# Kernel optimization log

Hardware: AMD Instinct MI355X
Metric: run time of the kernel (lower is better)

## Reference

```python
import jax
import jax.numpy as jnp
from jax import lax
import numpy as np

D_MODEL = 1024
BATCH = 8
SEQ = 4096
DEPTH = 2

CTX_LEN = 256
GRID_W = 64
ML_HEADS = 4
ML_DQK = 64
ML_DV = 128
ML_CHUNK = 64
MLA_HEADS = 8
MLA_Q_RANK = 384
MLA_KV_RANK = 256
MLA_NOPE = 64
MLA_ROPE = 32
MLA_V = 64
NA_HEADS = 8
NA_DH = 64
NA_WIN_R = 8
NA_WIN_C = 16
D_FF = 4 * D_MODEL
N_BRANCH = 3
ROPE_THETA = 10000.0
Q_BLOCK = 128
EPS = 1e-6
NEG_INF = -1e30
IN_SIZES = (
    ML_HEADS * ML_DQK, ML_HEADS * ML_DQK, ML_HEADS * ML_DV, ML_HEADS * ML_DV, 4 * ML_HEADS,
    MLA_Q_RANK, MLA_KV_RANK, MLA_ROPE,
    NA_HEADS * NA_DH, NA_HEADS * NA_DH, NA_HEADS * NA_DH,
    N_BRANCH * D_MODEL,
)
D_IN = sum(IN_SIZES)


def rms_norm(x, g):
    xf = x.astype(jnp.float32)
    y = xf * lax.rsqrt(jnp.mean(xf * xf, axis=-1, keepdims=True) + EPS)
    return (y * g.astype(jnp.float32)).astype(x.dtype)


def split_heads(t, n_heads):
    b, s, _ = t.shape
    return t.reshape(b, s, n_heads, -1)


def swap_ht(t):
    return t.transpose(0, 2, 1, 3)


def split_in(p):
    offsets = np.cumsum(IN_SIZES)[:-1].tolist()
    return jnp.split(p, offsets, axis=-1)


def attend(q, k, v, scale):
    s = jnp.einsum('bhqd,bhkd->bhqk', q, k).astype(jnp.float32) * scale
    p = jax.nn.softmax(s, axis=-1).astype(v.dtype)
    return jnp.einsum('bhqk,bhkd->bhqd', p, v)


def attend_blocked(q, k, v, scale):
    b, h, t, d = q.shape
    nb = t // Q_BLOCK
    qb = q.reshape(b, h, nb, Q_BLOCK, d).transpose(2, 0, 1, 3, 4)
    o = lax.map(lambda qi: attend(qi, k, v, scale), qb)
    return o.transpose(1, 2, 0, 3, 4).reshape(b, h, t, v.shape[-1])


def axial_rope_tables(t, dtype):
    nf = MLA_ROPE // 4
    inv = jnp.power(ROPE_THETA, -jnp.arange(nf, dtype=jnp.float32) / nf)
    pos = jnp.arange(t)
    ang_r = (pos // GRID_W).astype(jnp.float32)[:, None] * inv
    ang_c = (pos % GRID_W).astype(jnp.float32)[:, None] * inv
    return tuple(a[None, :, None, :].astype(dtype) for a in (jnp.cos(ang_r), jnp.sin(ang_r), jnp.cos(ang_c), jnp.sin(ang_c)))


def rotate(x, cos, sin):
    x1, x2 = jnp.split(x, 2, axis=-1)
    return jnp.concatenate([x1 * cos - x2 * sin, x2 * cos + x1 * sin], axis=-1)


def axial_rope(x, tabs):
    cos_r, sin_r, cos_c, sin_c = tabs
    half = x.shape[-1] // 2
    return jnp.concatenate([rotate(x[..., :half], cos_r, sin_r), rotate(x[..., half:], cos_c, sin_c)], axis=-1)


def mlstm_chunked(q, k, v, ig, lf, state, want_h):
    b, h, t, dk = q.shape
    nc = t // ML_CHUNK

    def chunks(a):
        return jnp.moveaxis(a.reshape(b, h, nc, ML_CHUNK, *a.shape[3:]), 2, 0)

    xs = tuple(chunks(a) for a in (q * dk ** -0.5, k, v, ig, lf))
    lower = jnp.tril(jnp.ones((ML_CHUNK, ML_CHUNK), dtype=bool))

    def step(carry, inp):
        C, n, m = carry
        qc, kc, vc, ic, fc = inp
        bcum = jnp.cumsum(fc, axis=-1)
        btot = bcum[..., -1]
        w_end = btot[..., None] - bcum + ic
        m_new = jnp.maximum(btot + m, jnp.max(w_end, axis=-1))
        a_state = jnp.exp(btot + m - m_new)
        wk = jnp.exp(w_end - m_new[..., None])
        C_new = a_state[..., None, None] * C + jnp.einsum('bhl,bhld,bhle->bhde', wk, kc, vc)
        n_new = a_state[..., None] * n + jnp.einsum('bhl,bhld->bhd', wk, kc)
        carry_new = (C_new, n_new, m_new)
        if not want_h:
            return carry_new, None
        dmat = jnp.where(lower, bcum[..., :, None] - bcum[..., None, :] + ic[..., None, :], -jnp.inf)
        inter = bcum + m[..., None]
        m_t = jnp.maximum(inter, jnp.max(dmat, axis=-1))
        a_inter = jnp.exp(inter - m_t)
        s = jnp.einsum('bhtd,bhsd->bhts', qc, kc) * jnp.exp(dmat - m_t[..., None])
        num = a_inter[..., None] * jnp.einsum('bhtd,bhde->bhte', qc, C) + jnp.einsum('bhts,bhse->bhte', s, vc)
        den = a_inter * jnp.einsum('bhtd,bhd->bht', qc, n) + jnp.sum(s, axis=-1)
        h_out = num / jnp.maximum(jnp.abs(den), jnp.exp(-m_t))[..., None]
        return carry_new, h_out

    state, hs = lax.scan(step, state, xs)
    if not want_h:
        return None, state
    return jnp.moveaxis(hs, 0, 2).reshape(b, h, t, -1), state


def mlstm_branch(lat, ctx, i_bias, f_bias, g_out, w_o, want_ctx):
    f32 = jnp.float32

    def prep(q, k, v, gates):
        b, t, _ = q.shape
        qh, kh, vh = (swap_ht(split_heads(a, ML_HEADS)).astype(f32) for a in (q, k, v))
        g = gates.astype(f32).reshape(b, t, 4, ML_HEADS).transpose(2, 0, 3, 1)
        dirs = [(g[2 * d] + i_bias[d].astype(f32)[None, :, None],
                 jax.nn.log_sigmoid(g[2 * d + 1] + f_bias[d].astype(f32)[None, :, None])) for d in range(2)]
        return qh, kh, vh, dirs

    ql, kl, vl, dl = prep(lat[0], lat[1], lat[2], lat[4])
    qc, kc, vc, dc = prep(ctx[0], ctx[1], ctx[2], ctx[4])
    b = qc.shape[0]
    zero = (jnp.zeros((b, ML_HEADS, ML_DQK, ML_DV), f32), jnp.zeros((b, ML_HEADS, ML_DQK), f32), jnp.zeros((b, ML_HEADS), f32))
    h_lat, h_ctx = [], []
    for d in range(2):
        flip = (lambda a: jnp.flip(a, axis=2)) if d == 1 else (lambda a: a)
        hc_d, st = mlstm_chunked(flip(qc), flip(kc), flip(vc), flip(dc[d][0]), flip(dc[d][1]), zero, want_ctx)
        hl_d, _ = mlstm_chunked(flip(ql), flip(kl), flip(vl), flip(dl[d][0]), flip(dl[d][1]), st, True)
        h_lat.append(flip(hl_d))
        if want_ctx:
            h_ctx.append(flip(hc_d))

    def out(hsum, o):
        bb, _, t, _ = hsum.shape
        hn = rms_norm(swap_ht(hsum), g_out.reshape(ML_HEADS, ML_DV)).reshape(bb, t, -1).astype(o.dtype)
        return (hn * jax.nn.sigmoid(o)) @ w_o

    y = out(h_lat[0] + h_lat[1], lat[3])
    yc = out(h_ctx[0] + h_ctx[1], ctx[3]) if want_ctx else None
    return y, yc


def mla_branch(lat, ctx, g_cq, w_uq, g_ckv, w_ukv, g_q, g_k, w_o, rope, want_ctx):
    scale = (MLA_NOPE + MLA_ROPE) ** -0.5

    def qkv(dq, dkv, kr, rope_tabs, need_q):
        b, t, _ = dkv.shape
        kv = (rms_norm(dkv, g_ckv) @ w_ukv).reshape(b, t, MLA_HEADS, MLA_NOPE + MLA_V)
        k_r = jnp.broadcast_to(kr[:, :, None, :], (b, t, MLA_HEADS, MLA_ROPE))
        k = rms_norm(jnp.concatenate([kv[..., :MLA_NOPE], k_r], axis=-1), g_k)
        q = None
        if need_q:
            q = rms_norm((rms_norm(dq, g_cq) @ w_uq).reshape(b, t, MLA_HEADS, MLA_NOPE + MLA_ROPE), g_q)
        if rope_tabs is not None:
            k = jnp.concatenate([k[..., :MLA_NOPE], axial_rope(k[..., MLA_NOPE:], rope_tabs)], axis=-1)
            q = jnp.concatenate([q[..., :MLA_NOPE], axial_rope(q[..., MLA_NOPE:], rope_tabs)], axis=-1)
        return (swap_ht(q) if need_q else None), swap_ht(k), swap_ht(kv[..., MLA_NOPE:])

    ql, kl, vl = qkv(*lat, rope, True)
    qc, kc, vc = qkv(*ctx, None, want_ctx)
    k_all = jnp.concatenate([kc, kl], axis=2)
    v_all = jnp.concatenate([vc, vl], axis=2)
    o = attend_blocked(ql, k_all, v_all, scale)
    b, _, t, _ = o.shape
    y = swap_ht(o).reshape(b, t, -1) @ w_o
    yc = None
    if want_ctx:
        oc = attend(qc, kc, vc, scale)
        yc = swap_ht(oc).reshape(b, oc.shape[2], -1) @ w_o
    return y, yc


def natten_branch(lat, ctx, g_q, g_k, rpb, w_o, want_ctx):
    scale = NA_DH ** -0.5
    f32 = jnp.float32

    def heads(q, k, v):
        q, k, v = (split_heads(a, NA_HEADS) for a in (q, k, v))
        return swap_ht(rms_norm(q, g_q)), swap_ht(rms_norm(k, g_k)), swap_ht(v)

    ql, kl, vl = heads(*lat)
    qc, kc, vc = heads(*ctx)
    b, h, t, dh = ql.shape
    rows = t // GRID_W
    wr = min(NA_WIN_R, rows)
    n_band = wr * GRID_W
    kg = kl.reshape(b, h, rows, GRID_W, dh)
    vg = vl.reshape(b, h, rows, GRID_W, dh)
    col = jnp.arange(GRID_W)
    cs = jnp.clip(col - NA_WIN_C // 2, 0, GRID_W - NA_WIN_C)
    col_ok = (col[None, :] >= cs[:, None]) & (col[None, :] < cs[:, None] + NA_WIN_C)
    dc_idx = jnp.clip(col[None, :] - col[:, None] + NA_WIN_C - 1, 0, 2 * NA_WIN_C - 2)

    def one_row(args):
        r, q_row = args
        rs = jnp.clip(r - wr // 2, 0, rows - wr)
        k_band = lax.dynamic_slice_in_dim(kg, rs, wr, axis=2)
        v_band = lax.dynamic_slice_in_dim(vg, rs, wr, axis=2)
        dr_idx = rs + jnp.arange(wr) - r + NA_WIN_R - 1
        bias = rpb[:, dr_idx[None, :, None], dc_idx[:, None, :]].astype(f32)
        s_win = jnp.einsum('bhqd,bhrkd->bhqrk', q_row, k_band).astype(f32) * scale + bias
        s_win = jnp.where(col_ok[:, None, :], s_win, NEG_INF)
        s_ctx = jnp.einsum('bhqd,bhcd->bhqc', q_row, kc).astype(f32) * scale
        p = jax.nn.softmax(jnp.concatenate([s_win.reshape(b, h, GRID_W, n_band), s_ctx], axis=-1), axis=-1).astype(vl.dtype)
        return (jnp.einsum('bhqn,bhnd->bhqd', p[..., :n_band], v_band.reshape(b, h, n_band, dh))
                + jnp.einsum('bhqc,bhcd->bhqd', p[..., n_band:], vc))

    o = lax.map(one_row, (jnp.arange(rows), jnp.moveaxis(ql.reshape(b, h, rows, GRID_W, dh), 2, 0)))
    y = o.transpose(1, 0, 3, 2, 4).reshape(b, t, h * dh) @ w_o
    yc = None
    if want_ctx:
        oc = attend(qc, kc, vc, scale)
        yc = swap_ht(oc).reshape(b, oc.shape[2], -1) @ w_o
    return y, yc


def merge(y_a, y_b, y_c, gate_pre, w_out):
    g = jax.nn.sigmoid(gate_pre.astype(jnp.float32)).astype(y_a.dtype)
    g_a, g_b, g_c = jnp.split(g, N_BRANCH, axis=-1)
    return (g_a * y_a + g_b * y_b + g_c * y_c) @ w_out


def token_mixer(h, hc, rope, want_ctx, w_in, ml_i_bias, ml_f_bias, ml_g_out, ml_w_o,
                mla_g_cq, mla_w_uq, mla_g_ckv, mla_w_ukv, mla_g_q, mla_g_k, mla_w_o,
                na_g_q, na_g_k, na_rpb, na_w_o, w_out):
    p = split_in(h @ w_in)
    pc = split_in(hc @ w_in)
    y_a, yc_a = mlstm_branch(p[0:5], pc[0:5], ml_i_bias, ml_f_bias, ml_g_out, ml_w_o, want_ctx)
    y_b, yc_b = mla_branch(p[5:8], pc[5:8], mla_g_cq, mla_w_uq, mla_g_ckv, mla_w_ukv, mla_g_q, mla_g_k, mla_w_o, rope, want_ctx)
    y_c, yc_c = natten_branch(p[8:11], pc[8:11], na_g_q, na_g_k, na_rpb, na_w_o, want_ctx)
    y = merge(y_a, y_b, y_c, p[11], w_out)
    yc = merge(yc_a, yc_b, yc_c, pc[11], w_out) if want_ctx else None
    return y, yc


def sqrelu_mlp(h, w1, w2):
    return jnp.square(jax.nn.relu(h @ w1)) @ w2
# ... rest of the reference not shown
```

## Files before the change

kernel.hip:

```cpp
#include <hip/hip_runtime.h>
#include <hip/hip_cooperative_groups.h>
#include <cstdio>
#include <cstdint>
namespace cg = cooperative_groups;

#define DI __device__ __forceinline__
#define LAS __attribute__((address_space(3)))
typedef unsigned short bf16_t;
typedef short bf16x8 __attribute__((ext_vector_type(8)));
typedef float f32x4 __attribute__((ext_vector_type(4)));
typedef float f32x16 __attribute__((ext_vector_type(16)));
typedef float f32x2_t __attribute__((ext_vector_type(2)));
typedef __bf16 bf16x2_t __attribute__((ext_vector_type(2)));
typedef unsigned u32x4 __attribute__((ext_vector_type(4)));
typedef unsigned u32x2 __attribute__((ext_vector_type(2)));

constexpr int D = 1024, NBATCH = 8, SEQ = 4096, CTXL = 256, DFF = 4096, DEPTH = 2;
constexpr int GB = 4, NGROUP = 2;
constexpr int MG_LAT = GB * SEQ, MG_CTX = GB * CTXL, MG = MG_LAT + MG_CTX;
constexpr int M_LAT = NBATCH * SEQ, M_CTX = NBATCH * CTXL, M_ALL = M_LAT + M_CTX;
constexpr int D_IN = 6832, NP = 6912;
constexpr int TALL = CTXL + SEQ;
constexpr int PC_MLQ = 0, PC_MLK = 256, PC_MLV = 512, PC_MLO = 1024, PC_NAQ = 1536, PC_NAK = 2048, PC_NAV = 2560,
              PC_DQ = 3072, PC_DKV = 3456, PC_KR = 3712, PC_GT = 3744, PC_MG = 3840;
constexpr int PC_AMLA = 3072, PC_Z = 2048;
constexpr int TW = 1792;
constexpr float EPS = 1e-6f;
constexpr float LOG2E = 1.4426950408889634f;

constexpr size_t MiB = 1u << 20;
constexpr size_t WS_CTL = 0, WS_ROPE = 512 * 1024, WS_MOD = 1 * MiB, WS_W = 2 * MiB, W_LAYER = 36 * MiB;
constexpr size_t WO_IN = 0, WO_MLWO = 13 * MiB + 512 * 1024, WO_MLAWO = WO_MLWO + 1 * MiB, WO_NAWO = WO_MLAWO + 1 * MiB, WO_UQ = WO_NAWO + 1 * MiB, WO_UKV = WO_UQ + 576 * 1024,
                 WO_WOUT = WO_UKV + 768 * 1024, WO_FF1 = WO_WOUT + 2 * MiB, WO_FF2 = WO_FF1 + 8 * MiB;
static_assert(WO_FF2 + 8 * MiB <= W_LAYER, "weights");
constexpr size_t WS_XCTX = 74 * MiB, WS_QC = 82 * MiB, WS_REG = 84 * MiB;
constexpr size_t WS_H = WS_REG, WS_P = 118 * MiB, WS_Q = 348 * MiB, WS_K = 372 * MiB, WS_V = 398 * MiB, WS_HD0 = 415 * MiB, WS_HD1 = 432 * MiB, WS_T = 415 * MiB;
constexpr size_t WS_ANA = 450 * MiB;
constexpr size_t WS_H2 = WS_REG, WS_U = 152 * MiB;
constexpr size_t WS_END = 511 * MiB;
static_assert(WS_P + (size_t)MG * NP * 2 <= WS_Q && WS_T + (size_t)MG * TW * 2 <= WS_END && WS_U + (size_t)M_ALL * DFF * 2 <= WS_END, "ws map");

constexpr int LDS_BYTES = 147456;

DI unsigned pk2(float lo, float hi) { f32x2_t v = {lo, hi}; bf16x2_t b = __builtin_convertvector(v, bf16x2_t); return __builtin_bit_cast(unsigned, b); }
DI bf16_t f2bf(float f) { return (bf16_t)(pk2(f, 0.f) & 0xffffu); }
DI float bf2f(bf16_t v) { return __uint_as_float(((unsigned)v) << 16); }
DI float bflo(unsigned w) { return __uint_as_float(w << 16); }
DI float bfhi(unsigned w) { return __uint_as_float(w & 0xffff0000u); }
template <int CTRL> DI float dpp_f(float v) { return __int_as_float(__builtin_amdgcn_update_dpp(0, __float_as_int(v), CTRL, 0xF, 0xF, true)); }
DI float sum4(float v) { v += dpp_f<0xB1>(v); v += dpp_f<0x4E>(v); return v; }
DI float sum8(float v) { v = sum4(v); v += dpp_f<0x141>(v); return v; }
DI float sum16(float v) { v = sum8(v); v += dpp_f<0x140>(v); return v; }
DI float wave_sum(float v) {
    v = sum16(v);
    const int iv = __float_as_int(v);
    return (__int_as_float(__builtin_amdgcn_readlane(iv, 0)) + __int_as_float(__builtin_amdgcn_readlane(iv, 16))) + (__int_as_float(__builtin_amdgcn_readlane(iv, 32)) + __int_as_float(__builtin_amdgcn_readlane(iv, 48)));
}
DI float shx(float v, int lane, int m) { return __int_as_float(__builtin_amdgcn_ds_bpermute((lane ^ m) << 2, __float_as_int(v))); }
DI float shu(float v, int lane, int d) { return __int_as_float(__builtin_amdgcn_ds_bpermute(((lane - d) & 63) << 2, __float_as_int(v))); }
DI float rdl63(float v) { return __int_as_float(__builtin_amdgcn_readlane(__float_as_int(v), 63)); }
DI float sigmoidf_(float x) { return __builtin_amdgcn_rcpf(1.f + __expf(-x)); }

namespace pg8 {
constexpr int BM = 256, BK = 64, HALF = 128, HTB = HALF * BK * 2, NXCD = 8, WGM = 8;
DI int lds_byte(int r, int c) { const int st = (r >> 4) * 2 + (c >> 5), rr = r & 15, cc = c & 31, ob = rr * 64 + cc * 2; return st * 1024 + (ob ^ (((ob >> 9) & 1) << 5)); }
DI void stage_rc(int b, int& R, int& C) { const int st = b / 1024, sb = b % 1024, swz = sb ^ (((sb >> 9) & 1) << 5); R = (st >> 1) * 16 + swz / 64; C = (st & 1) * 32 + (swz % 64) / 2; }
DI int perm32(int rho) { const int n = rho >> 4, i = rho & 15; return 8 * (i >> 2) + 4 * n + (i & 3); }
struct Unit { int pm, pn, br; };
struct Gemm { const bf16_t* A; int lda; const bf16_t* Bt; int M, N, K; int a1 = 0, a2 = 0; int bbr = 0; };
struct StaticOrder {
    int nM, nN, nwg, G, c;
    DI void init(int M, int N, int G_, int c_) { nM = M / BM; nN = N / BM; nwg = nM * nN; G = G_; c = c_; }
    DI bool next(int i, Unit& u) const {
        const long L = (long)i * G + c; if (L >= nwg) return false;
        int wgid = (int)L; { const int q = nwg / NXCD, r = nwg % NXCD, xcd = wgid % NXCD, off = wgid / NXCD; wgid = (xcd < r ? xcd * (q + 1) : r * (q + 1) + (xcd - r) * q) + off; }
        const int nig = WGM * nN, gid = wgid / nig, fm = gid * WGM, gsz = (nM - fm) < WGM ? (nM - fm) : WGM;
        u.pm = fm + ((wgid % nig) % gsz); u.pn = (wgid % nig) / gsz; u.br = 0; return true;
    }
    DI bool keep(const Unit&) const { return false; }
};
struct CtxSkipOrder {
    StaticOrder T; int G, c;
    DI void init(int G_, int c_) { T.init(MG_LAT, NP, G_, c_); G = G_; c = c_; }
    DI bool next(int i, Unit& u) const {
        const int L = i * G + c;
        if (L < 64 * 27) return T.next(i, u);
        const int x = L - 64 * 27; if (x >= 36) return false;
        const int q = x / 9, k = x - 9 * q;
        u.pm = 64 + q; u.pn = (k < 3) ? 1 + k : (k < 7 ? 5 + k : 6 + k); u.br = 0; return true;
    }
    DI bool keep(const Unit&) const { return false; }
};
struct SplitOrder {
    StaticOrder T; int split;
    DI void init(int M, int N, int G_, int c_, int split_) { T.init(M, N, G_, c_); split = split_; }
    DI bool next(int i, Unit& u) const { if (!T.next(i, u)) return false; u.br = (u.pn >= split) ? 1 : 0; return true; }
    DI bool keep(const Unit&) const { return false; }
};
struct MergeOrder {
    StaticOrder T;
    DI void init(int M, int N, int G_, int c_) { T.init(M, N, G_, c_); }
    DI bool next(int i, Unit& u) const { const int t = i / 3; if (!T.next(t, u)) return false; u.br = i - 3 * t; return true; }
    DI bool keep(const Unit& u) const { return u.br < 2; }
};
#define PG8_ABASE(u) ((const char*)g.A + (size_t)(u).pm * tstepA + (size_t)((u).br == 0 ? 0 : ((u).br == 1 ? g.a1 : g.a2)) * 2)
#define PG8_BBASE(u) ((const char*)g.Bt + (size_t)(u).pn * tstepB + (size_t)(u).br * g.bbr * 2)
template <class Epi, class Sched>
DI void gemm_phase(LAS unsigned char* lds, const Gemm g, const Sched& S, const Epi& E) {
    int tid = threadIdx.x; asm volatile("" : "+v"(tid));
    const int wid = __builtin_amdgcn_readfirstlane(tid >> 6), lane = tid & 63, wr = wid >> 2, wc = wid & 3, fr = lane & 15, fq = lane >> 4;
    const int K = g.K, nt = K / BK, lda = g.lda;
    unsigned voffA[2], voffB[2];
#pragma unroll
    for (int i = 0; i < 2; ++i) { int R, C; stage_rc(tid * 16 + i * 8192, R, C); const int Rb = (R & ~31) + perm32(R & 31);
        voffA[i] = (unsigned)(R * lda + C) * 2u; voffB[i] = (unsigned)(Rb * K + C) * 2u; }
    const size_t kstep = (size_t)(BK * 2);
    const size_t hstepA = (size_t)HALF * lda * 2, hstepB = (size_t)HALF * K * 2;
    const size_t tstepA = 2 * hstepA, tstepB = 2 * hstepB;
    const unsigned ldsw = (unsigned)wid * 1024u;
    const int aoff = lds_byte(wr * 64 + fr, fq * 8), boff = lds_byte(wc * 32 + fr, fq * 8);
#define PG8_SA(b, h) (((b) * 2 + (h)) * HTB)
#define PG8_SB(b, h) ((4 + (b) * 2 + (h)) * HTB)
#define PG8_STAGE(bufoff, gbase, voff) do { _Pragma("unroll") for (int _i = 0; _i < 2; ++_i) \
        __builtin_amdgcn_global_load_lds((const unsigned*)((const char*)(gbase) + (voff)[_i]), (LAS unsigned*)(lds + (bufoff) + ldsw + _i * 8192), 16, 0, 0); } while (0)
#define PG8_LDA(dst, b, h) do { _Pragma("unroll") for (int m = 0; m < 4; ++m) _Pragma("unroll") for (int k = 0; k < 2; ++k) dst[m][k] = *(const LAS bf16x8*)(lds + PG8_SA(b, h) + aoff + m * 2048 + k * 1024); } while (0)
#define PG8_LDB(dst, b, h) do { _Pragma("unroll") for (int n = 0; n < 2; ++n) _Pragma("unroll") for (int k = 0; k < 2; ++k) dst[n][k] = *(const LAS bf16x8*)(lds + PG8_SB(b, h) + boff + n * 2048 + k * 1024); } while (0)
#define PG8_MMA(ai, bj, At, Bt) do { __builtin_amdgcn_s_setprio(1); _Pragma("unroll") for (int m = 0; m < 4; ++m) _Pragma("unroll") for (int n = 0; n < 2; ++n) _Pragma("unroll") for (int k = 0; k < 2; ++k) \
        acc[ai][bj][m][n] = __builtin_amdgcn_mfma_f32_16x16x32_bf16(Bt[n][k], At[m][k], acc[ai][bj][m][n], 0, 0, 0); __builtin_amdgcn_s_setprio(0); } while (0)
#define PG8_WAIT_V(n) asm volatile("s_waitcnt vmcnt(" #n ")" ::: "memory")
#define PG8_WAIT_L(n) asm volatile("s_waitcnt lgkmcnt(" #n ")" ::: "memory")
#define PG8_BAR __builtin_amdgcn_s_barrier()
#define PG8_SCHED __builtin_amdgcn_sched_barrier(0)
    Unit cur, nxt; int ui = 0;
    if (!S.next(0, cur)) return;
    f32x4 acc[2][2][4][2];
#pragma unroll
    for (int a = 0; a < 2; ++a)
#pragma unroll
        for (int b = 0; b < 2; ++b)
#pragma unroll
            for (int m = 0; m < 4; ++m)
#pragma unroll
                for (int n = 0; n < 2; ++n) acc[a][b][m][n] = (f32x4){0.f, 0.f, 0.f, 0.f};
    bf16x8 At[4][2], B0[2][2], B1[2][2];
    const char* cA = PG8_ABASE(cur); const char* cB = PG8_BBASE(cur);
    PG8_STAGE(PG8_SB(0, 0), cB, voffB); PG8_STAGE(PG8_SB(0, 1), cB + hstepB, voffB); PG8_STAGE(PG8_SA(0, 0), cA, voffA); PG8_STAGE(PG8_SA(0, 1), cA + hstepA, voffA);
    if (wr == 1) PG8_BAR;
    PG8_WAIT_V(2); PG8_BAR;
    PG8_STAGE(PG8_SB(1, 0), cB + kstep, voffB); PG8_STAGE(PG8_SA(1, 0), cA + kstep, voffA); PG8_STAGE(PG8_SB(1, 1), cB + hstepB + kstep, voffB);
    PG8_WAIT_V(6); PG8_BAR;
    for (;;) {
        const bool has_next = S.next(ui + 1, nxt);
        const char* nA = has_next ? PG8_ABASE(nxt) : cA; const char* nB = has_next ? PG8_BBASE(nxt) : cB;
        for (int t = 0; t < nt; t += 2) {
            const bool last = (t == nt - 2);
            const char* a1 = cA + (size_t)(t + 1) * kstep;
            const char* a2 = last ? nA : cA + (size_t)(t + 2) * kstep; const char* b2 = last ? nB : cB + (size_t)(t + 2) * kstep;
            const char* a3 = a2 + kstep; const char* b3 = b2 + kstep;
            PG8_LDB(B0, 0, 0); PG8_LDB(B1, 0, 1); PG8_SCHED; PG8_LDA(At, 0, 0); PG8_STAGE(PG8_SA(1, 1), a1 + hstepA, voffA);
            PG8_WAIT_V(8); PG8_WAIT_L(0); PG8_BAR; PG8_MMA(0, 0, At, B0); PG8_MMA(0, 1, At, B1); PG8_BAR; PG8_SCHED;
            PG8_LDA(At, 0, 1); PG8_STAGE(PG8_SB(0, 0), b2, voffB); PG8_STAGE(PG8_SB(0, 1), b2 + hstepB, voffB); PG8_STAGE(PG8_SA(0, 0), a2, voffA);
            PG8_WAIT_V(8); PG8_WAIT_L(0); PG8_BAR; PG8_MMA(1, 0, At, B0); PG8_MMA(1, 1, At, B1); PG8_BAR; PG8_SCHED;
            PG8_LDB(B0, 1, 0); PG8_LDB(B1, 1, 1); PG8_SCHED; PG8_LDA(At, 1, 0); PG8_STAGE(PG8_SA(0, 1), a2 + hstepA, voffA);
            PG8_WAIT_V(8); PG8_WAIT_L(0); PG8_BAR; PG8_MMA(0, 0, At, B0); PG8_MMA(0, 1, At, B1); PG8_BAR; PG8_SCHED;
            PG8_LDA(At, 1, 1); PG8_STAGE(PG8_SB(1, 0), b3, voffB); PG8_STAGE(PG8_SB(1, 1), b3 + hstepB, voffB); PG8_STAGE(PG8_SA(1, 0), a3, voffA);
            PG8_WAIT_V(8); PG8_WAIT_L(0); PG8_BAR; PG8_MMA(1, 0, At, B0); PG8_MMA(1, 1, At, B1); PG8_BAR; PG8_SCHED;
        }
        if (wr == 0) PG8_BAR;
        { int t2 = threadIdx.x; asm volatile("" : "+v"(t2)); E(acc, cur, wr, wc, t2 & 15, (t2 & 63) >> 4); }
        if (!has_next) break;
// ... 43 lines not shown
};
struct EpiMerge {
    bf16_t* P;
    DI void operator()(f32x4 (&acc)[2][2][4][2], const Unit& u, int wr, int wc, int fr, int fq) const {
        const int row0 = u.pm * BM + wr * 64 + fr, col0 = u.pn * BM + wc * 32 + 8 * fq;
        const int gc = PC_MG + u.br * D;
#pragma unroll
        for (int ai = 0; ai < 2; ++ai)
#pragma unroll
            for (int m = 0; m < 4; ++m) { bf16_t* rowp = P + (size_t)(row0 + ai * HALF + m * 16) * NP;
#pragma unroll
                for (int bj = 0; bj < 2; ++bj) { const int c = col0 + bj * HALF;
                    const u32x4 ga = *(const u32x4*)(rowp + gc + c);
                    float xa[8]; xa[0] = bflo(ga.x); xa[1] = bfhi(ga.x); xa[2] = bflo(ga.y); xa[3] = bfhi(ga.y); xa[4] = bflo(ga.z); xa[5] = bfhi(ga.z); xa[6] = bflo(ga.w); xa[7] = bfhi(ga.w);
                    f32x4& v0 = acc[ai][bj][m][0]; f32x4& v1 = acc[ai][bj][m][1];
                    if (u.br < 2) {
                        const u32x4 gb = *(const u32x4*)(rowp + gc + D + c);
                        float xb[8]; xb[0] = bflo(gb.x); xb[1] = bfhi(gb.x); xb[2] = bflo(gb.y); xb[3] = bfhi(gb.y); xb[4] = bflo(gb.z); xb[5] = bfhi(gb.z); xb[6] = bflo(gb.w); xb[7] = bfhi(gb.w);
#pragma unroll
                        for (int j = 0; j < 4; ++j) { v0[j] *= (1.f + __expf(-xb[j])) * __builtin_amdgcn_rcpf(1.f + __expf(-xa[j])); v1[j] *= (1.f + __expf(-xb[4 + j])) * __builtin_amdgcn_rcpf(1.f + __expf(-xa[4 + j])); }
                    } else {
                        u32x4 w; w.x = pk2(v0[0] * sigmoidf_(xa[0]), v0[1] * sigmoidf_(xa[1])); w.y = pk2(v0[2] * sigmoidf_(xa[2]), v0[3] * sigmoidf_(xa[3]));
                        w.z = pk2(v1[0] * sigmoidf_(xa[4]), v1[1] * sigmoidf_(xa[5])); w.w = pk2(v1[2] * sigmoidf_(xa[6]), v1[3] * sigmoidf_(xa[7]));
                        *(u32x4*)(rowp + PC_Z + c) = w;
                    } } }
    }
};
struct EpiRes {
    const float* src_lat; const float* src_ctx; float* dst_lat; float* dst_ctx; const float* modl; int goff; int nlat, latoff, ctxoff;
    DI void operator()(const f32x4 (&acc)[2][2][4][2], const Unit& u, int wr, int wc, int fr, int fq) const {
        const int row0 = u.pm * BM + wr * 64 + fr, col0 = u.pn * BM + wc * 32 + 8 * fq;
        const int trow = u.pm * BM;
        const bool lat = trow < nlat;
        const int b = lat ? (latoff + trow) / SEQ : NBATCH;
        const float* gate = modl + (size_t)b * 6 * D + goff;
        const float* sb = lat ? src_lat + (long)latoff * D : src_ctx + ((long)ctxoff - nlat) * D;
        float* db = lat ? dst_lat + (long)latoff * D : dst_ctx + ((long)ctxoff - nlat) * D;
        f32x4 gv[2][2];
#pragma unroll
        for (int bj = 0; bj < 2; ++bj)
#pragma unroll
            for (int n = 0; n < 2; ++n) gv[bj][n] = *(const f32x4*)(gate + col0 + bj * HALF + 4 * n);
#pragma unroll
        for (int ai = 0; ai < 2; ++ai)
#pragma unroll
            for (int m = 0; m < 4; ++m) { const size_t ro = (size_t)(row0 + ai * HALF + m * 16) * D + col0;
#pragma unroll
                for (int bj = 0; bj < 2; ++bj)
#pragma unroll
                    for (int n = 0; n < 2; ++n) { const f32x4 s = *(const f32x4*)(sb + ro + bj * HALF + 4 * n);
                        *(f32x4*)(db + ro + bj * HALF + 4 * n) = s + gv[bj][n] * acc[ai][bj][m][n]; } }
    }
};
}


#define XB_TMO      128
#define XB_XCNT(j)  (256  + 64 * (j))
#define XB_XSUB(j)  (1280 + 64 * (j))
#define XB_XGEN(j)  (2304 + 64 * (j))
#define XB_TOP      3328
#define XB_TOPGEN   3392
#define XCD_BAR_WORDS 3456
#define XB_SPIN_CAP (1u << 22)
DI unsigned xb_ld(unsigned* p)              { return __hip_atomic_load(p, __ATOMIC_RELAXED, __HIP_MEMORY_SCOPE_AGENT); }
DI unsigned xb_add(unsigned* p, unsigned v) { return __hip_atomic_fetch_add(p, v, __ATOMIC_RELAXED, __HIP_MEMORY_SCOPE_AGENT); }
DI unsigned xb_xcc_id() { return (unsigned)__builtin_amdgcn_s_getreg((3 << 11) | 20) & 0xFu; }
#define XB_SPIN(cond, bar) do { unsigned _sp = 0; while (cond) { \
    if ((++_sp & 255u) == 0u) { if (xb_ld(&(bar)[XB_TMO])) break; if (_sp > XB_SPIN_CAP) { atomicAdd(&(bar)[XB_TMO], 1u); break; } } } } while (0)
struct XcdBarrier { unsigned* bar; unsigned x; volatile LAS unsigned* st; };
DI XcdBarrier xcd_barrier_post(unsigned* bar, volatile LAS unsigned* st) {
    XcdBarrier b; b.bar = bar; b.x = xb_xcc_id(); b.st = st;
    if (threadIdx.x == 0) (void)xb_add(&bar[XB_XCNT(b.x)], 1u);
    return b;
}
DI void xcd_barrier_complete(unsigned* bar, unsigned x, unsigned& nloc, unsigned& nx) {
    const unsigned G = gridDim.x * gridDim.y * gridDim.z;
    unsigned sum, cnt, mine, sp = 0u;
    for (;;) {
        sum = 0u; cnt = 0u; mine = 0u;
#pragma unroll
        for (unsigned j = 0; j < 16; ++j) { const unsigned c = xb_ld(&bar[XB_XCNT(j)]); sum += c; cnt += (c > 0u) ? 1u : 0u; mine = (j == x) ? c : mine; }
        if (sum == G) break;
        __builtin_amdgcn_s_sleep(1);
        if ((++sp & 255u) == 0u) { if (xb_ld(&bar[XB_TMO])) break; if (sp > XB_SPIN_CAP) { atomicAdd(&bar[XB_TMO], 1u); break; } }
    }
    nloc = mine > 0u ? mine : 1u; nx = cnt > 0u ? cnt : 1u;
}
DI void xcd_barrier(const XcdBarrier& b) {
    asm volatile("s_waitcnt vmcnt(0)" ::: "memory");
    __syncthreads();
    if (threadIdx.x == 0) {
        unsigned* bar = b.bar;
        __builtin_amdgcn_s_waitcnt(0);
        unsigned nloc = b.st[0], nx = b.st[1];
        if (nloc == 0u) { xcd_barrier_complete(bar, b.x, nloc, nx); b.st[0] = nloc; b.st[1] = nx; }
        const unsigned old = xb_add(&bar[XB_XSUB(b.x)], 1u);
        const unsigned gen = old / nloc;
        if (old + 1u == (gen + 1u) * nloc) {
            __builtin_amdgcn_fence(__ATOMIC_RELEASE, "agent");
            asm volatile("s_waitcnt vmcnt(0)" ::: "memory");
            const unsigned og = xb_add(&bar[XB_TOP], 1u);
            const unsigned tg = og / nx;
            if (og + 1u == (tg + 1u) * nx) xb_add(&bar[XB_TOPGEN], 1u);
            else XB_SPIN(xb_ld(&bar[XB_TOPGEN]) == tg, bar);
            __builtin_amdgcn_fence(__ATOMIC_ACQUIRE, "agent");
            xb_add(&bar[XB_XGEN(b.x)], 1u);
            asm volatile("s_waitcnt vmcnt(0)" ::: "memory");
        } else {
            XB_SPIN(xb_ld(&bar[XB_XGEN(b.x)]) == gen, bar);
            __builtin_amdgcn_fence(__ATOMIC_ACQUIRE, "agent");
            asm volatile("s_waitcnt vmcnt(0)" ::: "memory");
        }
    }
    __syncthreads();
}

struct Args {
    const float* in[27];
    float* out; unsigned char* ws;
};
// ... 50 lines not shown
    else if ((r -= WT_NAWO) < WT_WOUT) { j.src = a->in[24] + (size_t)l * D * D; j.dst = (bf16_t*)(wb + WO_WOUT); j.K = D; j.N = D; NT = 16; }
    else if ((r -= WT_WOUT) < WT_FF1) { j.src = a->in[25] + (size_t)l * D * DFF; j.dst = (bf16_t*)(wb + WO_FF1); j.K = D; j.N = DFF; NT = 64; }
    else { r -= WT_FF1; j.src = a->in[26] + (size_t)l * DFF * D; j.dst = (bf16_t*)(wb + WO_FF2); j.K = DFF; j.N = D; NT = 16; }
    j.nt = r % NT; j.kt = r / NT;
    return j;
}
DI void wconv_range(char* lds, KArgs a, int first, int last, int stride) {
    int it = first; float v[8];
    if (it < last) { const WJob j = wconv_decode(a, it); wconv_load(j, v); }
    while (it < last) {
        const WJob j = wconv_decode(a, it);
        const int nx = it + stride; float v2[8];
#pragma unroll
        for (int q = 0; q < 8; ++q) v2[q] = 0.f;
        if (nx < last) { const WJob jn = wconv_decode(a, nx); wconv_load(jn, v2); }
        wconv_store(lds, j, v);
#pragma unroll
        for (int q = 0; q < 8; ++q) v[q] = v2[q];
        it = nx;
    }
    __syncthreads();
}
DI void mod_item(char* lds, KArgs a, int item) {
    float* sv = (float*)lds;
    float* red = sv + 9 * 1024;
    const int tid = threadIdx.x, l = item / 96, n0 = (item % 96) * 64;
    for (int i = tid; i < 9 * 1024; i += 512) { const float c = (i < 8 * 1024) ? a->in[1][i] : a->in[3][i - 8 * 1024]; sv[i] = c / (1.f + __expf(-c)); }
    __syncthreads();
    const int kg = tid >> 6, c = tid & 63;
    const float* w = a->in[4] + (size_t)l * D * 6 * D + n0 + c;
    float acc[9];
#pragma unroll
    for (int r = 0; r < 9; ++r) acc[r] = 0.f;
    for (int k0 = kg; k0 < D; k0 += 64) { float wv[8];
#pragma unroll
        for (int q = 0; q < 8; ++q) wv[q] = w[(size_t)(k0 + 8 * q) * 6 * D];
#pragma unroll
        for (int q = 0; q < 8; ++q)
#pragma unroll
            for (int r = 0; r < 9; ++r) acc[r] += sv[r * 1024 + k0 + 8 * q] * wv[q]; }
#pragma unroll
    for (int r = 0; r < 9; ++r) red[(kg * 9 + r) * 64 + c] = acc[r];
    __syncthreads();
    float* mod = (float*)(a->ws + WS_MOD) + (size_t)l * 9 * 6 * D;
    for (int i = tid; i < 9 * 64; i += 512) { const int r = i >> 6, cc = i & 63; float s = a->in[5][(size_t)l * 6 * D + n0 + cc];
#pragma unroll
        for (int q = 0; q < 8; ++q) s += red[(q * 9 + r) * 64 + cc];
        mod[(size_t)r * 6 * D + n0 + cc] = s; }
    __syncthreads();
}

DI void unpack8(const u32x4& w, float* o) { o[0] = bflo(w.x); o[1] = bfhi(w.x); o[2] = bflo(w.y); o[3] = bfhi(w.y); o[4] = bflo(w.z); o[5] = bfhi(w.z); o[6] = bflo(w.w); o[7] = bfhi(w.w); }
DI u32x4 packv8(const float* o) { u32x4 w; w.x = pk2(o[0], o[1]); w.y = pk2(o[2], o[3]); w.z = pk2(o[4], o[5]); w.w = pk2(o[6], o[7]); return w; }
DI void norm_phase(const float* src_lat, const float* src_ctx, int nlat, int ntot, int latoff, int ctxoff,
                   const float* __restrict__ gnorm, const float* __restrict__ modl, int shoff, int scoff, bf16_t* dst) {
    int tx_ = threadIdx.x; asm volatile("" : "+v"(tx_));
    const int lane = tx_ & 63, gw = blockIdx.x * 8 + (tx_ >> 6), nw = gridDim.x * 8;
    for (int r = gw; r < ntot; r += nw) {
        const bool lat = r < nlat;
        const float* x = lat ? src_lat + (size_t)(latoff + r) * D : src_ctx + (size_t)(ctxoff + r - nlat) * D;
        const int b = lat ? (latoff + r) / SEQ : NBATCH;
        const float* mb = modl + (size_t)b * 6 * D;
        f32x4 v[4], g[4], sc[4], sh[4]; float ss = 0.f;
#pragma unroll
        for (int i = 0; i < 4; ++i) { const int c = lane * 4 + 256 * i; v[i] = *(const f32x4*)(x + c); g[i] = *(const f32x4*)(gnorm + c); sc[i] = *(const f32x4*)(mb + scoff + c); sh[i] = *(const f32x4*)(mb + shoff + c); }
#pragma unroll
        for (int i = 0; i < 4; ++i) ss += v[i][0] * v[i][0] + v[i][1] * v[i][1] + v[i][2] * v[i][2] + v[i][3] * v[i][3];
        ss = wave_sum(ss);
        const float rstd = rsqrtf(ss * (1.f / D) + EPS);
#pragma unroll
        for (int i = 0; i < 4; ++i) { const int c = lane * 4 + 256 * i;
            f32x4 y;
#pragma unroll
            for (int j = 0; j < 4; ++j) y[j] = (v[i][j] * rstd * g[i][j]) * (1.f + sc[i][j]) + sh[i][j];
            u32x2 w; w.x = pk2(y[0], y[1]); w.y = pk2(y[2], y[3]);
            *(u32x2*)(dst + (size_t)r * D + c) = w; }
    }
}

DI void prep_phase(KArgs a, int l, bool want_ctx, bf16_t* P, const bf16_t* T, bf16_t* Qb, bf16_t* Qc, bf16_t* Kb, bf16_t* Vb, const float* ropetab) {
    int tx_ = threadIdx.x; asm volatile("" : "+v"(tx_));
    const int lane = tx_ & 63, gw = blockIdx.x * 8 + (tx_ >> 6), nw = gridDim.x * 8;
    const int hd = lane >> 3, k = lane & 7;
    const float* gq = a->in[17] + l * 96; const float* gk = a->in[18] + l * 96;
    float gqn[8], gqr[4], gkn[8], gkr[4], nqw[16];
#pragma unroll
    for (int i = 0; i < 8; ++i) { gqn[i] = gq[8 * k + i]; gkn[i] = gk[8 * k + i]; }
#pragma unroll
    for (int i = 0; i < 4; ++i) { gqr[i] = gq[64 + 4 * k + i]; gkr[i] = gk[64 + 4 * k + i]; }
    const float QS = 0.10206207261596577f * LOG2E, NAS = 0.125f * LOG2E;
    { const float* nw_ = (lane < 32) ? a->in[20] + l * 64 : a->in[21] + l * 64; const float sc_ = (lane < 32) ? NAS : 1.f;
#pragma unroll
      for (int i = 0; i < 16; ++i) nqw[i] = nw_[16 * (lane & 3) + i] * sc_; }
    const int sec = k >> 2, second = (k >> 1) & 1;
    for (int r = gw; r < MG; r += nw) {
        const bool lat = r < MG_LAT;
        int bl, tt, tall;
        if (lat) { bl = r / SEQ; tt = r % SEQ; tall = CTXL + tt; } else { const int rc = r - MG_LAT; bl = rc / CTXL; tt = rc % CTXL; tall = tt; }
        const bool need_q = lat || want_ctx;
        bf16_t* Pr = P + (size_t)r * NP; const bf16_t* Tr = T + (size_t)r * TW;
        const u32x4 d0 = *(const u32x4*)(Pr + PC_DQ + 8 * lane);
        u32x4 d1 = (u32x4){0u, 0u, 0u, 0u}; if (lane < 16) d1 = *(const u32x4*)(Pr + PC_DQ + 512 + 8 * lane);
        const u32x2 krw = *(const u32x2*)(Pr + PC_KR + 4 * k);
        const u32x4 tqn = *(const u32x4*)(Tr + hd * 96 + 8 * k); const u32x2 tqr = *(const u32x2*)(Tr + hd * 96 + 64 + 4 * k);
        const u32x4 tkn = *(const u32x4*)(Tr + 768 + hd * 128 + 8 * k), tv = *(const u32x4*)(Tr + 768 + hd * 128 + 64 + 8 * k);
        u32x4 na0 = *(const u32x4*)(Pr + PC_NAQ + 16 * lane), na1 = *(const u32x4*)(Pr + PC_NAQ + 16 * lane + 8);
// ... 456 lines not shown
                    p.Q = P + (size_t)(MG_LAT + bl * CTXL) * NP + PC_NAQ + hh * 64; p.O = P + (size_t)(MG_LAT + bl * CTXL) * NP + PC_NAQ + hh * 64;
                    p.r0 = 0; p.rlo = 0; p.nb = 0; p.ntiles = 4;
                    p.Kc = P + (size_t)(MG_LAT + bl * CTXL) * NP + PC_NAK + hh * 64; p.Vc = P + (size_t)(MG_LAT + bl * CTXL) * NP + PC_NAV + hh * 64;
                    p.Kb = p.Kc; p.Vb = p.Vc; p.rpb = a->in[22] + (size_t)(l * 8 + hh) * 465; }
                if (fix) attn_unit<1, true>(lds, p); else attn_unit<1, false>(lds, p);
            }
        }
    }
    mlC_phase(lds, P, ws, HD0, HD1);
}

__global__ void __launch_bounds__(512, 2) fwd_kernel(Args a_unused) {
    KArgs a = (KArgs)__builtin_amdgcn_kernarg_segment_ptr();
    extern __shared__ __attribute__((aligned(16))) unsigned char lds_raw[];
    cg::grid_group grid = cg::this_grid();
    char* lds = (char*)lds_raw;
    LAS unsigned char* ldsl = (LAS unsigned char*)lds_raw;
    const int G = gridDim.x, bid = blockIdx.x;
    { volatile LAS unsigned* st0 = (volatile LAS unsigned*)(lds_raw + 140032); if (threadIdx.x == 0) { st0[0] = 0u; st0[1] = 0u; } }
    __syncthreads();
    const XcdBarrier xbar = xcd_barrier_post((unsigned*)(a->ws + WS_CTL) + 4096, (volatile LAS unsigned*)(lds_raw + 140032));
#define GSYNC() xcd_barrier(xbar)
    unsigned char* ws = a->ws;
#define mod ((float*)(ws + WS_MOD))
#define xctx ((float*)(ws + WS_XCTX))
#define Hb ((bf16_t*)(ws + WS_H))
#define P ((bf16_t*)(ws + WS_P))
#define H2 ((bf16_t*)(ws + WS_H2))
#define U ((bf16_t*)(ws + WS_U))
#define Tb ((bf16_t*)(ws + WS_T))
#define Qb ((bf16_t*)(ws + WS_Q))
#define Qcb ((bf16_t*)(ws + WS_QC))
#define Kb ((bf16_t*)(ws + WS_K))
#define Vb ((bf16_t*)(ws + WS_V))
#define HD0 ((bf16_t*)(ws + WS_HD0))
#define HD1 ((bf16_t*)(ws + WS_HD1))
    if (bid < 192) mod_item(lds, a, bid);
    if (bid == 255 || (G < 256 && bid == 0)) { for (int i = threadIdx.x; i < 512; i += 512) { const int pos = i >> 3, f = i & 7; float sn, cs; sincosf((float)pos * expf(-(float)f * 0.125f * 9.210340371976184f), &sn, &cs);
        float* rt = (float*)(ws + WS_ROPE); rt[2 * i] = cs; rt[2 * i + 1] = sn; } }
    wconv_range(lds, a, bid, WT_LAYER, G);
    grid.sync();

#pragma unroll 1
    for (int l = 0; l < DEPTH; ++l) {
        asm volatile("" : "+s"(ws));
        const bool want_ctx = (l < DEPTH - 1);
#define modl (mod + (size_t)l * 9 * 6 * D)
#define wb (ws + WS_W + (size_t)l * W_LAYER)
#define xin_lat ((l == 0) ? a->in[0] : (const float*)a->out)
#define xin_ctx ((l == 0) ? a->in[2] : (const float*)xctx)
#pragma unroll 1
        for (int g = 0; g < NGROUP; ++g) {
            asm volatile("" : "+s"(ws));
            norm_phase(xin_lat, xin_ctx, MG_LAT, MG, g * MG_LAT, g * MG_CTX, a->in[6] + l * D, modl, 0, D, Hb);
            GSYNC();
            if (want_ctx) { pg8::Gemm gm{Hb, D, (const bf16_t*)(wb + WO_IN), MG, NP, D}; pg8::StaticOrder S; S.init(MG, NP, G, bid);
              pg8::EpiStore E{P, NP, 0}; pg8::gemm_phase(ldsl, gm, S, E); }
            else { pg8::Gemm gm{Hb, D, (const bf16_t*)(wb + WO_IN), MG, NP, D}; pg8::CtxSkipOrder S; S.init(G, bid);
              pg8::EpiStore E{P, NP, 0}; pg8::gemm_phase(ldsl, gm, S, E); }
            if (l == 0 && bid >= 44) wconv_range(lds, a, WT_LAYER + g * (WT_LAYER / 2) + (bid - 44), WT_LAYER + (g + 1) * (WT_LAYER / 2), G - 44);
            GSYNC();
            { pg8::SplitOrder S; S.init(MG, TW, G, bid, 3); pg8::Gemm gm{P + PC_DQ, NP, (const bf16_t*)(wb + WO_UQ), MG, TW, 384, PC_DKV - PC_DQ, 0, 0};
              pg8::EpiStore E{Tb, TW, 0}; pg8::gemm_phase(ldsl, gm, S, E); }
            mlA_phase(lds, a, l, P, ws);
            GSYNC();
            prep_phase(a, l, want_ctx, P, Tb, Qb, Qcb, Kb, Vb, (const float*)(ws + WS_ROPE));
            mlB_phase(lds, ws);
            GSYNC();
            mixer_phase(lds, a, l, want_ctx, (unsigned*)(ws + WS_CTL) + (l * NGROUP + g) * 16, ws, P, Qb, Qcb, Kb, Vb, HD0, HD1);
            GSYNC();
            const int mrows = want_ctx ? MG : MG_LAT;
            mlcomb_phase(a, l, mrows, P, HD0, HD1);
            GSYNC();
            { pg8::MergeOrder S; S.init(mrows, D, G, bid);
              pg8::Gemm gm{P + PC_MLO, NP, (const bf16_t*)(wb + WO_MLWO), mrows, D, 512, PC_AMLA - PC_MLO, PC_NAQ - PC_MLO, D * 512};
              pg8::EpiMerge E{P}; pg8::gemm_phase(ldsl, gm, S, E); }
            GSYNC();
            { pg8::Gemm gm{P + PC_Z, NP, (const bf16_t*)(wb + WO_WOUT), mrows, D, D}; pg8::StaticOrder S; S.init(mrows, D, G, bid);
              pg8::EpiRes E{xin_lat, xin_ctx, a->out, xctx, modl, 2 * D, MG_LAT, g * MG_LAT, g * MG_CTX}; pg8::gemm_phase(ldsl, gm, S, E); }
            GSYNC();
        }
        const int frows = want_ctx ? M_ALL : M_LAT;
        norm_phase(a->out, xctx, M_LAT, frows, 0, 0, a->in[7] + l * D, modl, 3 * D, 4 * D, H2);
        GSYNC();
        { pg8::Gemm gm{H2, D, (const bf16_t*)(wb + WO_FF1), frows, DFF, D}; pg8::StaticOrder S; S.init(frows, DFF, G, bid);
          pg8::EpiStore E{U, DFF, 1}; pg8::gemm_phase(ldsl, gm, S, E); }
        GSYNC();
        { pg8::Gemm gm{U, DFF, (const bf16_t*)(wb + WO_FF2), frows, D, DFF}; pg8::StaticOrder S; S.init(frows, D, G, bid);
          pg8::EpiRes E{a->out, xctx, a->out, xctx, modl, 5 * D, M_LAT, 0, 0}; pg8::gemm_phase(ldsl, gm, S, E); }
        GSYNC();
    }
}

extern "C" void kernel_launch(void* const* d_in, const int* in_sizes, int n_in, void* d_out, int out_size, void* d_ws, size_t ws_size, hipStream_t stream) {
    static int grid = 0;
    if (grid == 0) {
        if (n_in != 27 || in_sizes[0] != M_LAT * D || out_size != M_LAT * D || ws_size < 512 * MiB) {
            fprintf(stderr, "kernel_launch: unexpected shapes (n_in %d, in0 %d, out %d, ws %zu); nothing launched\n", n_in, n_in > 0 ? in_sizes[0] : -1, out_size, ws_size); grid = -1; return; }
        int dev = 0, cus = 0, per_cu = 0;
        hipGetDevice(&dev); hipDeviceGetAttribute(&cus, hipDeviceAttributeMultiprocessorCount, dev);
        if (hipFuncSetAttribute((const void*)fwd_kernel, hipFuncAttributeMaxDynamicSharedMemorySize, LDS_BYTES) != hipSuccess) { fprintf(stderr, "hipFuncSetAttribute failed\n"); grid = -1; return; }
        hipOccupancyMaxActiveBlocksPerMultiprocessor(&per_cu, (const void*)fwd_kernel, 512, LDS_BYTES);
        if (per_cu < 1) { fprintf(stderr, "occupancy query says %d blocks/CU\n", per_cu); per_cu = 1; }
        (void)hipGetLastError();
        grid = cus;
    }
    if (grid < 0) return;
    (void)hipMemsetAsync((char*)d_ws + WS_CTL, 0, 65536, stream);
    Args a{};
    for (int i = 0; i < 27; ++i) a.in[i] = (const float*)d_in[i];
    a.out = (float*)d_out; a.ws = (unsigned char*)d_ws;
    void* args[] = {&a};
    hipError_t e = hipLaunchCooperativeKernel((const void*)fwd_kernel, dim3(grid), dim3(512), args, LDS_BYTES, stream);
    if (e != hipSuccess) fprintf(stderr, "cooperative launch failed: %s (grid %d)\n", hipGetErrorString(e), grid);
}
```

Before: 5.150 ms.

## Split-K the context FF2 GEMM into partials and fuse reduction into next layer

The context rows of the second MLP GEMM are now computed as an 8-way split-K into fp32 partial buffers, each split with a rotated block assignment. This spreads the small context GEMM over more workgroups so it fills the tail of the latent FF2 work. The partials are summed and the gated residual is applied at the start of the next layer, which costs an extra fixup pass and a grid sync. The barrier spin loop also gains an s_sleep, which lowers polling pressure but may add wake-up latency.

```diff
diff --git a/kernel.hip b/kernel.hip
--- a/kernel.hip
+++ b/kernel.hip
@@ -36,6 +36,7 @@
 constexpr size_t WS_XCTX = 74 * MiB, WS_QC = 82 * MiB, WS_REG = 84 * MiB;
 constexpr size_t WS_H = WS_REG, WS_P = 118 * MiB, WS_Q = 348 * MiB, WS_K = 372 * MiB, WS_V = 398 * MiB, WS_HD0 = 415 * MiB, WS_HD1 = 432 * MiB, WS_T = 415 * MiB;
 constexpr size_t WS_ANA = 450 * MiB;
+constexpr size_t WS_PART = 424 * MiB;
 constexpr size_t WS_H2 = WS_REG, WS_U = 152 * MiB;
 constexpr size_t WS_END = 511 * MiB;
 static_assert(WS_P + (size_t)MG * NP * 2 <= WS_Q && WS_T + (size_t)MG * TW * 2 <= WS_END && WS_U + (size_t)M_ALL * DFF * 2 <= WS_END, "ws map");
@@ -67,7 +68,7 @@
 DI void stage_rc(int b, int& R, int& C) { const int st = b / 1024, sb = b % 1024, swz = sb ^ (((sb >> 9) & 1) << 5); R = (st >> 1) * 16 + swz / 64; C = (st & 1) * 32 + (swz % 64) / 2; }
 DI int perm32(int rho) { const int n = rho >> 4, i = rho & 15; return 8 * (i >> 2) + 4 * n + (i & 3); }
 struct Unit { int pm, pn, br; };
-struct Gemm { const bf16_t* A; int lda; const bf16_t* Bt; int M, N, K; int a1 = 0, a2 = 0; int bbr = 0; };
+struct Gemm { const bf16_t* A; int lda; const bf16_t* Bt; int M, N, K; int a1 = 0, a2 = 0; int bbr = 0; int ldb = 0; };
 struct StaticOrder {
     int nM, nN, nwg, G, c;
     DI void init(int M, int N, int G_, int c_) { nM = M / BM; nN = N / BM; nwg = nM * nN; G = G_; c = c_; }
@@ -109,13 +110,13 @@
 DI void gemm_phase(LAS unsigned char* lds, const Gemm g, const Sched& S, const Epi& E) {
     int tid = threadIdx.x; asm volatile("" : "+v"(tid));
     const int wid = __builtin_amdgcn_readfirstlane(tid >> 6), lane = tid & 63, wr = wid >> 2, wc = wid & 3, fr = lane & 15, fq = lane >> 4;
-    const int K = g.K, nt = K / BK, lda = g.lda;
+    const int K = g.K, nt = K / BK, lda = g.lda, ldb = g.ldb ? g.ldb : g.K;
     unsigned voffA[2], voffB[2];
 #pragma unroll
     for (int i = 0; i < 2; ++i) { int R, C; stage_rc(tid * 16 + i * 8192, R, C); const int Rb = (R & ~31) + perm32(R & 31);
-        voffA[i] = (unsigned)(R * lda + C) * 2u; voffB[i] = (unsigned)(Rb * K + C) * 2u; }
+        voffA[i] = (unsigned)(R * lda + C) * 2u; voffB[i] = (unsigned)(Rb * ldb + C) * 2u; }
     const size_t kstep = (size_t)(BK * 2);
-    const size_t hstepA = (size_t)HALF * lda * 2, hstepB = (size_t)HALF * K * 2;
+    const size_t hstepA = (size_t)HALF * lda * 2, hstepB = (size_t)HALF * ldb * 2;
     const size_t tstepA = 2 * hstepA, tstepB = 2 * hstepB;
     const unsigned ldsw = (unsigned)wid * 1024u;
     const int aoff = lds_byte(wr * 64 + fr, fq * 8), boff = lds_byte(wc * 32 + fr, fq * 8);
@@ -265,6 +266,20 @@
                         *(f32x4*)(db + ro + bj * HALF + 4 * n) = s + gv[bj][n] * acc[ai][bj][m][n]; } }
     }
 };
+struct EpiPartial {
+    float* dst;
+    DI void operator()(const f32x4 (&acc)[2][2][4][2], const Unit& u, int wr, int wc, int fr, int fq) const {
+        const int row0 = u.pm * BM + wr * 64 + fr, col0 = u.pn * BM + wc * 32 + 8 * fq;
+#pragma unroll
+        for (int ai = 0; ai < 2; ++ai)
+#pragma unroll
+            for (int m = 0; m < 4; ++m) { float* rp = dst + (size_t)(row0 + ai * HALF + m * 16) * D + col0;
+#pragma unroll
+                for (int bj = 0; bj < 2; ++bj)
+#pragma unroll
+                    for (int n = 0; n < 2; ++n) *(f32x4*)(rp + bj * HALF + 4 * n) = acc[ai][bj][m][n]; }
+    }
+};
 }
 
 
@@ -279,7 +294,7 @@
 DI unsigned xb_ld(unsigned* p)              { return __hip_atomic_load(p, __ATOMIC_RELAXED, __HIP_MEMORY_SCOPE_AGENT); }
 DI unsigned xb_add(unsigned* p, unsigned v) { return __hip_atomic_fetch_add(p, v, __ATOMIC_RELAXED, __HIP_MEMORY_SCOPE_AGENT); }
 DI unsigned xb_xcc_id() { return (unsigned)__builtin_amdgcn_s_getreg((3 << 11) | 20) & 0xFu; }
-#define XB_SPIN(cond, bar) do { unsigned _sp = 0; while (cond) { \
+#define XB_SPIN(cond, bar) do { unsigned _sp = 0; while (cond) { __builtin_amdgcn_s_sleep(1); \
     if ((++_sp & 255u) == 0u) { if (xb_ld(&(bar)[XB_TMO])) break; if (_sp > XB_SPIN_CAP) { atomicAdd(&(bar)[XB_TMO], 1u); break; } } } } while (0)
 struct XcdBarrier { unsigned* bar; unsigned x; volatile LAS unsigned* st; };
 DI XcdBarrier xcd_barrier_post(unsigned* bar, volatile LAS unsigned* st) {
@@ -436,6 +451,17 @@
 
 DI void unpack8(const u32x4& w, float* o) { o[0] = bflo(w.x); o[1] = bfhi(w.x); o[2] = bflo(w.y); o[3] = bfhi(w.y); o[4] = bflo(w.z); o[5] = bfhi(w.z); o[6] = bflo(w.w); o[7] = bfhi(w.w); }
 DI u32x4 packv8(const float* o) { u32x4 w; w.x = pk2(o[0], o[1]); w.y = pk2(o[2], o[3]); w.z = pk2(o[4], o[5]); w.w = pk2(o[6], o[7]); return w; }
+DI void ctx_fixup(float* xc, const float* parts, const float* pgate, int row0, int nrows) {
+    int tx_ = threadIdx.x; asm volatile("" : "+v"(tx_));
+    const int lane = tx_ & 63, gw = blockIdx.x * 8 + (tx_ >> 6), nw = gridDim.x * 8;
+    for (int r = row0 + gw; r < row0 + nrows; r += nw) {
+#pragma unroll
+        for (int i = 0; i < 4; ++i) { const int c = lane * 4 + 256 * i; f32x4 sm = *(const f32x4*)(parts + (size_t)r * D + c);
+#pragma unroll
+            for (int ks = 1; ks < 8; ++ks) sm += *(const f32x4*)(parts + (size_t)ks * M_CTX * D + (size_t)r * D + c);
+            *(f32x4*)(xc + (size_t)r * D + c) = *(const f32x4*)(xc + (size_t)r * D + c) + *(const f32x4*)(pgate + c) * sm; }
+    }
+}
 DI void norm_phase(const float* src_lat, const float* src_ctx, int nlat, int ntot, int latoff, int ctxoff,
                    const float* __restrict__ gnorm, const float* __restrict__ modl, int shoff, int scoff, bf16_t* dst) {
     int tx_ = threadIdx.x; asm volatile("" : "+v"(tx_));
@@ -998,6 +1024,10 @@
 #pragma unroll 1
         for (int g = 0; g < NGROUP; ++g) {
             asm volatile("" : "+s"(ws));
+            if (l == 1 && g == 0) {
+                ctx_fixup(xctx, (const float*)(ws + WS_PART), mod + (size_t)NBATCH * 6 * D + 5 * D, 0, M_CTX);
+                GSYNC();
+            }
             norm_phase(xin_lat, xin_ctx, MG_LAT, MG, g * MG_LAT, g * MG_CTX, a->in[6] + l * D, modl, 0, D, Hb);
             GSYNC();
             if (want_ctx) { pg8::Gemm gm{Hb, D, (const bf16_t*)(wb + WO_IN), MG, NP, D}; pg8::StaticOrder S; S.init(MG, NP, G, bid);
@@ -1032,8 +1062,16 @@
         { pg8::Gemm gm{H2, D, (const bf16_t*)(wb + WO_FF1), frows, DFF, D}; pg8::StaticOrder S; S.init(frows, DFF, G, bid);
           pg8::EpiStore E{U, DFF, 1}; pg8::gemm_phase(ldsl, gm, S, E); }
         GSYNC();
-        { pg8::Gemm gm{U, DFF, (const bf16_t*)(wb + WO_FF2), frows, D, DFF}; pg8::StaticOrder S; S.init(frows, D, G, bid);
+        { pg8::Gemm gm{U, DFF, (const bf16_t*)(wb + WO_FF2), M_LAT, D, DFF}; pg8::StaticOrder S; S.init(M_LAT, D, G, bid);
           pg8::EpiRes E{a->out, xctx, a->out, xctx, modl, 5 * D, M_LAT, 0, 0}; pg8::gemm_phase(ldsl, gm, S, E); }
+        if (want_ctx) {
+#pragma unroll 1
+            for (int ks = 0; ks < 8; ++ks) {
+                pg8::Gemm gm{U + (size_t)M_LAT * DFF + ks * 512, DFF, (const bf16_t*)(wb + WO_FF2) + ks * 512, M_CTX, D, 512, 0, 0, 0, DFF};
+                pg8::StaticOrder S; S.init(M_CTX, D, G, (bid - 32 * ks + G) % G);
+                pg8::EpiPartial E{(float*)(ws + WS_PART) + (size_t)ks * M_CTX * D}; pg8::gemm_phase(ldsl, gm, S, E);
+            }
+        }
         GSYNC();
     }
 }
```

Result: no change. 5.123 ms (-0.5%).
